# Optimization experiments

Measured on AMD Instinct MI355X. Metric: run time of the kernel, lower is better.

Reference implementation:

```python
import math
import jax
import jax.numpy as jnp
from jax import lax

D_MODEL = 2048
BATCH = 2
SEQ = 4096
DEPTH = 4

SSM_GROUPS = 32
SSM_CH = 16
SSM_STATE = 64
SSM_WIDTH = SSM_GROUPS * SSM_CH
SSM_DT_MIN = 1e-3
SSM_DT_MAX = 1e-1
DN_HEADS = 6
DN_HEAD_DIM = 128
DN_WIDTH = DN_HEADS * DN_HEAD_DIM
DN_CONV = 4
DN_CHUNK = 64
ATTN_HEADS = 6
ATTN_HEAD_DIM = 128
ATTN_WIDTH = ATTN_HEADS * ATTN_HEAD_DIM
DILATED_PAIRS = ((128, 1), (512, 4), (2048, 16))
ATTN_BLOCK = 128
N_BUCKETS = 32
REL_MAX_DIST = 2048
D_MIX = SSM_WIDTH + DN_WIDTH + ATTN_WIDTH
IN_SPLITS = (SSM_WIDTH, ATTN_WIDTH, ATTN_WIDTH, ATTN_WIDTH, 3 * DN_WIDTH, DN_WIDTH, DN_HEADS, DN_HEADS)
N_IN_COLS = SSM_WIDTH + 3 * ATTN_WIDTH + 4 * DN_WIDTH + 2 * DN_HEADS
D_FF = 5632
NORM_EPS = 1e-6
NEG_INF = -1e30


def rms_norm(x, gain):
    xf = x.astype(jnp.float32)
    y = xf * lax.rsqrt(jnp.mean(xf * xf, axis=-1, keepdims=True) + NORM_EPS)
    return (y * gain.astype(jnp.float32)).astype(x.dtype)


def l2_normalize(x):
    return x * lax.rsqrt(jnp.sum(x * x, axis=-1, keepdims=True) + NORM_EPS)


def swiglu(h, w_gate, w_up, w_down):
    return (jax.nn.silu(h @ w_gate) * (h @ w_up)) @ w_down


def causal_depthwise_conv(x, w):
    k_width, channels = w.shape
    return lax.conv_general_dilated(x, w[:, None, :], window_strides=(1,), padding=((k_width - 1, 0),),
                                    dimension_numbers=('NWC', 'WIO', 'NWC'), feature_group_count=channels)


def s5_layer(u, lam_re, lam_im, b_re, b_im, c_re, c_im, d_skip, log_dt, glu_w, glu_b):
    bsz, seq, _ = u.shape
    f32 = jnp.float32
    uf = u.astype(f32).reshape(bsz, seq, SSM_GROUPS, SSM_CH)
    lam = lax.complex(lam_re.astype(f32), lam_im.astype(f32))
    dt = jnp.exp(log_dt.astype(f32))[:, None]
    lam_bar = jnp.exp(lam * dt)
    b = lax.complex(b_re.astype(f32), b_im.astype(f32))
    b_bar = ((lam_bar - 1.0) / lam)[..., None] * b
    c = lax.complex(c_re.astype(f32), c_im.astype(f32))
    bu = jnp.einsum('gpc,bsgc->bsgp', b_bar, uf.astype(jnp.complex64))
    a = jnp.broadcast_to(lam_bar, bu.shape)

    def combine(e1, e2):
        a1, b1 = e1
        a2, b2 = e2
        return a1 * a2, a2 * b1 + b2

    _, states = lax.associative_scan(combine, (a, bu), axis=1)
    y = jnp.einsum('gcp,bsgp->bsgc', c, states).real + d_skip.astype(f32).reshape(SSM_GROUPS, SSM_CH) * uf
    y = jax.nn.gelu(y.reshape(bsz, seq, SSM_WIDTH))
    return y * jax.nn.sigmoid(y @ glu_w.astype(f32) + glu_b.astype(f32))


def to_chunks(t, chunk):
    bsz, seq, heads = t.shape[:3]
    t = t.reshape(bsz, seq // chunk, chunk, heads, *t.shape[3:])
    return jnp.moveaxis(t, 3, 1)


def gated_delta_rule(q, k, v, g, beta):
    bsz, seq, heads, dk = q.shape
    dv = v.shape[-1]
    q = to_chunks(q * dk ** -0.5, DN_CHUNK)
    k, v = to_chunks(k, DN_CHUNK), to_chunks(v, DN_CHUNK)
    g, beta = to_chunks(g, DN_CHUNK), to_chunks(beta, DN_CHUNK)
    gc = jnp.cumsum(g, axis=-1)
    idx = jnp.arange(DN_CHUNK)
    causal = idx[:, None] >= idx[None, :]
    strict = idx[:, None] > idx[None, :]
    decay = jnp.exp(jnp.where(causal, gc[..., :, None] - gc[..., None, :], NEG_INF))
    k_beta = k * beta[..., None]
    a_mat = jnp.where(strict, jnp.einsum('bhnck,bhnek->bhnce', k_beta, k) * decay, 0.0)
    eye = jnp.eye(DN_CHUNK, dtype=jnp.float32)
    t_inv = lax.linalg.triangular_solve(eye + a_mat, jnp.broadcast_to(eye, a_mat.shape),
                                        left_side=True, lower=True, unit_diagonal=True)
    u = jnp.einsum('bhnce,bhnev->bhncv', t_inv, v * beta[..., None])
    w = jnp.einsum('bhnce,bhnek->bhnck', t_inv, k_beta * jnp.exp(gc)[..., None])
    attn = jnp.einsum('bhnck,bhnek->bhnce', q, k) * decay
    q_dec = q * jnp.exp(gc)[..., None]
    k_tail = k * jnp.exp(gc[..., -1:] - gc)[..., None]
    chunk_decay = jnp.exp(gc[..., -1])
    xs = tuple(jnp.moveaxis(t, 2, 0) for t in (q_dec, k_tail, u, w, attn, chunk_decay))

    def step(state, inp):
        qd, kt, un, wn, an, dec = inp
        v_new = un - jnp.einsum('bhck,bhkv->bhcv', wn, state)
        o = jnp.einsum('bhck,bhkv->bhcv', qd, state) + jnp.einsum('bhce,bhev->bhcv', an, v_new)
        state = state * dec[..., None, None] + jnp.einsum('bhck,bhcv->bhkv', kt, v_new)
        return state, o

    state0 = jnp.zeros((bsz, heads, dk, dv), jnp.float32)
    _, o = lax.scan(step, state0, xs)
    o = jnp.moveaxis(o, 0, 2).reshape(bsz, heads, seq, dv)
    return jnp.swapaxes(o, 1, 2)


def t5_bucket(dist):
    max_exact = N_BUCKETS // 2
    d = jnp.maximum(dist, 1).astype(jnp.float32)
    large = max_exact + jnp.log(d / max_exact) / math.log(REL_MAX_DIST / max_exact) * (N_BUCKETS - max_exact)
    large = jnp.minimum(large.astype(jnp.int32), N_BUCKETS - 1)
    return jnp.where(dist < max_exact, dist, large)


def dilated_branch(q, k, v, rel_bias, window, dil):
    bsz, seq, heads, dh = q.shape
    blk = ATTN_BLOCK
    sub_len = seq // dil
    n_blocks = -(-sub_len // blk)
    sub_pad = n_blocks * blk

    def to_sub(t):
        t = t.astype(jnp.float32).reshape(bsz, sub_len, dil, heads, dh).transpose(0, 2, 1, 3, 4)
        return jnp.pad(t, ((0, 0), (0, 0), (0, sub_pad - sub_len), (0, 0), (0, 0)))

    def band(t):
        tp = jnp.pad(t, ((0, 0), (0, 0), (blk, 0), (0, 0), (0, 0)))
        prev = tp[:, :, :sub_pad].reshape(bsz, dil, n_blocks, blk, heads, dh)
        cur = tp[:, :, blk:].reshape(bsz, dil, n_blocks, blk, heads, dh)
        return jnp.concatenate([prev, cur], axis=3)

    qb = to_sub(q).reshape(bsz, dil, n_blocks, blk, heads, dh) * dh ** -0.5
    kb = band(to_sub(k))
    vb = band(to_sub(v))
    rel = blk + jnp.arange(blk)[:, None] - jnp.arange(2 * blk)[None, :]
    key_idx = jnp.arange(n_blocks)[:, None] * blk + jnp.arange(2 * blk)[None, :] - blk
    valid = ((rel >= 0) & (rel <= window // dil))[None] & (key_idx >= 0)[:, None, :]
    bias = jnp.moveaxis(rel_bias.astype(jnp.float32)[t5_bucket(jnp.maximum(rel, 0) * dil)], -1, 0)
    logits = jnp.einsum('bgnqhd,bgnkhd->bhgnqk', qb, kb) + bias[None, :, None, None]
    logits = jnp.where(valid[None, None, None], logits, NEG_INF)
    m = jnp.max(logits, axis=-1, keepdims=True)
    p = jnp.exp(logits - m)
    s = jnp.sum(p, axis=-1, keepdims=True)
    o = jnp.einsum('bhgnqk,bgnkhd->bgnqhd', p / s, vb)
    lse = (m + jnp.log(s))[..., 0].reshape(bsz, heads, dil, sub_pad)[..., :sub_len]
    o = o.reshape(bsz, dil, sub_pad, heads, dh)[:, :, :sub_len].transpose(0, 2, 1, 3, 4).reshape(bsz, seq, heads, dh)
    lse = lse.transpose(0, 3, 2, 1).reshape(bsz, seq, heads)
    return o, lse


def dilated_attention(q, k, v, rel_bias):
    outs, lses = [], []
    for window, dil in DILATED_PAIRS:
        o, lse = dilated_branch(q, k, v, rel_bias, window, dil)
        outs.append(o)
        lses.append(lse)
    weights = jax.nn.softmax(jnp.stack(lses, axis=0), axis=0)
    return jnp.einsum('gbsh,gbshd->bshd', weights, jnp.stack(outs, axis=0))


def hybrid_mixer(h, w_in, w_out, ssm_lambda_re, ssm_lambda_im, ssm_b_re, ssm_b_im, ssm_c_re, ssm_c_im,
                 ssm_d, ssm_log_dt, ssm_glu_w, ssm_glu_b, ssm_out_gain, dn_conv_w, dn_a_log, dn_dt_bias,
                 dn_norm_gain, attn_out_gain, rel_bias):
    bsz, seq, _ = h.shape
    f32 = jnp.float32
    proj = h @ w_in
    cuts = [sum(IN_SPLITS[:i + 1]) for i in range(len(IN_SPLITS) - 1)]
    u_ssm, a_q, a_k, a_v, dn_qkv, dn_z, dn_a, dn_b = jnp.split(proj, cuts, axis=-1)

    y_ssm = rms_norm(s5_layer(u_ssm, ssm_lambda_re, ssm_lambda_im, ssm_b_re, ssm_b_im, ssm_c_re, ssm_c_im,
                              ssm_d, ssm_log_dt, ssm_glu_w, ssm_glu_b), ssm_out_gain)

    qkv = jax.nn.silu(causal_depthwise_conv(dn_qkv, dn_conv_w)).astype(f32)
    d_q, d_k, d_v = [t.reshape(bsz, seq, DN_HEADS, DN_HEAD_DIM) for t in jnp.split(qkv, 3, axis=-1)]
    d_q, d_k = l2_normalize(d_q), l2_normalize(d_k)
    beta = jax.nn.sigmoid(dn_b.astype(f32))
    g = -jnp.exp(dn_a_log.astype(f32)) * jax.nn.softplus(dn_a.astype(f32) + dn_dt_bias.astype(f32))
    o_dn = gated_delta_rule(d_q, d_k, d_v, g, beta)
    o_dn = rms_norm(o_dn, dn_norm_gain) * jax.nn.silu(dn_z.astype(f32).reshape(bsz, seq, DN_HEADS, DN_HEAD_DIM))
    y_dn = o_dn.reshape(bsz, seq, DN_WIDTH)

    at_q, at_k, at_v = [t.reshape(bsz, seq, ATTN_HEADS, ATTN_HEAD_DIM) for t in (a_q, a_k, a_v)]
    o_at = dilated_attention(at_q, at_k, at_v, rel_bias).reshape(bsz, seq, ATTN_WIDTH)
    y_at = rms_norm(o_at, attn_out_gain)

    mix = jnp.concatenate([y_ssm.astype(h.dtype), y_dn.astype(h.dtype), y_at.astype(h.dtype)], axis=-1)
    return mix @ w_out


def setup_inputs(seed: int = 0) -> dict:
    key = jax.random.key(seed)
    ks = jax.random.split(key, 24)
    f32 = jnp.float32

    def nrm(k, shape, scale):
        return scale * jax.random.normal(k, shape, f32)

    x = jax.random.normal(ks[0], (BATCH, SEQ, D_MODEL), f32)
    norm_gains = 1.0 + nrm(ks[1], (DEPTH, 6, D_MODEL), 0.05)
    ffn_w_gate = nrm(ks[2], (DEPTH, 2, D_MODEL, D_FF), D_MODEL ** -0.5)
    ffn_w_up = nrm(ks[3], (DEPTH, 2, D_MODEL, D_FF), D_MODEL ** -0.5)
    ffn_w_down = nrm(ks[4], (DEPTH, 2, D_FF, D_MODEL), D_FF ** -0.5)
    w_in = nrm(ks[5], (DEPTH, D_MODEL, N_IN_COLS), D_MODEL ** -0.5)
    w_out = nrm(ks[6], (DEPTH, D_MIX, D_MODEL), D_MIX ** -0.5)
    n_idx = jnp.arange(SSM_STATE, dtype=f32)
    ssm_lambda_re = -0.5 + nrm(ks[7], (DEPTH, SSM_GROUPS, SSM_STATE), 0.01)
    ssm_lambda_im = math.pi * n_idx + nrm(ks[8], (DEPTH, SSM_GROUPS, SSM_STATE), 0.01)
# ... rest of the reference not shown
```

## Files before the change

### kernel.hip

```cpp
#include <hip/hip_runtime.h>
#include <cstdio>
#include <cstdint>
namespace pg8 {
#define PG8_LAS __attribute__((address_space(3)))
typedef unsigned short bf16_t;
typedef short bf16x8 __attribute__((ext_vector_type(8)));
typedef float f32x4 __attribute__((ext_vector_type(4)));
typedef unsigned u32x4 __attribute__((ext_vector_type(4)));
constexpr int BM = 256, BK = 64, HALF = 128, HTB = HALF * BK * 2  , STAGE_BYTES = 8 * HTB, NXCD = 8, WGM = 8;

__host__ __device__ __forceinline__ int lds_byte(int r, int c) { const int st = (r >> 4) * 2 + (c >> 5), rr = r & 15, cc = c & 31, ob = rr * 64 + cc * 2; return st * 1024 + (ob ^ (((ob >> 9) & 1) << 5)); }
__host__ __device__ __forceinline__ void stage_rc(int b, int& R, int& C) { const int st = b / 1024, sb = b % 1024, swz = sb ^ (((sb >> 9) & 1) << 5); R = (st >> 1) * 16 + swz / 64; C = (st & 1) * 32 + (swz % 64) / 2; }
__host__ __device__ __forceinline__ int perm32(int rho) { const int n = rho >> 4, i = rho & 15; return 8 * (i >> 2) + 4 * n + (i & 3); }

struct Unit { int pm, pn; };
struct Gemm { const bf16_t* A; const bf16_t* Bt; int M, N, K; };

struct StaticOrder {
    int nM, nN, nwg, G, c;
    __host__ __device__ void init(int M, int N, int G_, int c_) { nM = M / BM; nN = N / BM; nwg = nM * nN; G = G_; c = c_; }
    __host__ __device__ bool next(int i, Unit& u) const {
        const long L = (long)i * G + c; if (L >= nwg) return false;
        int wgid = (int)L; { const int q = nwg / NXCD, r = nwg % NXCD, xcd = wgid % NXCD, off = wgid / NXCD; wgid = (xcd < r ? xcd * (q + 1) : r * (q + 1) + (xcd - r) * q) + off; }
        const int nig = WGM * nN, gid = wgid / nig, fm = gid * WGM, gsz = (nM - fm) < WGM ? (nM - fm) : WGM;
// ... 278 lines not shown
            else XB_SPIN(xb_ld(&bar[XB_TOPGEN]) == tg, bar);
            __builtin_amdgcn_fence(__ATOMIC_ACQUIRE, "agent");
            xb_add(&bar[XB_XGEN(b.x)], 1u);
            asm volatile("s_waitcnt vmcnt(0)" ::: "memory");
        } else {
            XB_SPIN(xb_ld(&bar[XB_XGEN(b.x)]) == gen, bar);
            __builtin_amdgcn_fence(__ATOMIC_ACQUIRE, "agent");
            asm volatile("s_waitcnt vmcnt(0)" ::: "memory");
        }
    }
    __syncthreads();
}

struct Args { const float* in[24]; float* out; unsigned char* ws; int ph_lo, ph_hi; };
__device__ __forceinline__ float shx(int lane, float v, int o) { return __int_as_float(__builtin_amdgcn_ds_bpermute((lane ^ o) << 2, __float_as_int(v))); }
__device__ __forceinline__ float wave_sum(int lane, float v) {
#pragma unroll
    for (int o = 1; o < 64; o <<= 1) v += shx(lane, v, o);
    return v;
}
__device__ __forceinline__ float wave_max(int lane, float v) {
#pragma unroll
    for (int o = 1; o < 64; o <<= 1) v = fmaxf(v, shx(lane, v, o));
    return v;
}
__device__ __forceinline__ unsigned pk2(float lo, float hi) { return pg8::cvt_pk_bf16(lo, hi); }
__device__ __forceinline__ f32x4 zero_acc() { float z = 0.f; asm volatile("" : "+v"(z)); return (f32x4){z, z, z, z}; }
__device__ __forceinline__ float bf_lo(unsigned w) { return __uint_as_float(w << 16); }
__device__ __forceinline__ float bf_hi(unsigned w) { return __uint_as_float(w & 0xffff0000u); }
__device__ __forceinline__ float sigmoidf_(float x) { return 1.0f / (1.0f + expf(-x)); }
__device__ __forceinline__ float siluf_(float x) { return x / (1.0f + expf(-x)); }
#define LDS_WAIT() asm volatile("s_waitcnt lgkmcnt(0)" ::: "memory")

__device__ __forceinline__ void transpose_item(const float* W, int ldw, int k0, int ns0, int nvalid, bf16_t* WT, int K, int nd0, LAS float* scr, int lane, bool vec4) {
    if (vec4) { const int c4 = lane & 7, kr = lane >> 3;
#pragma unroll
        for (int i = 0; i < 8; ++i) { const int kk = 8 * i + kr; const f32x4 v = *(const f32x4*)(W + (size_t)(k0 + kk) * ldw + ns0 + 4 * c4);
            scr[kk * 33 + 4 * c4] = v.x; scr[kk * 33 + 4 * c4 + 1] = v.y; scr[kk * 33 + 4 * c4 + 2] = v.z; scr[kk * 33 + 4 * c4 + 3] = v.w; } }
    else { const int c = lane & 31;
#pragma unroll 8
        for (int i = 0; i < 32; ++i) { const int kk = 2 * i + (lane >> 5); scr[kk * 33 + c] = (c < nvalid) ? W[(size_t)(k0 + kk) * ldw + ns0 + c] : 0.f; } }
    LDS_WAIT(); asm volatile("" ::: "memory");
    const int c8 = lane & 7;
#pragma unroll
    for (int j = 0; j < 4; ++j) { const int n = (lane >> 3) + 8 * j; const LAS float* s = scr + (8 * c8) * 33 + n;
        u32x4 o; o.x = pk2(s[0 * 33], s[1 * 33]); o.y = pk2(s[2 * 33], s[3 * 33]); o.z = pk2(s[4 * 33], s[5 * 33]); o.w = pk2(s[6 * 33], s[7 * 33]);
        *(u32x4*)(WT + (size_t)(nd0 + n) * K + k0 + 8 * c8) = o; }
    LDS_WAIT(); asm volatile("" ::: "memory");
}
__device__ __forceinline__ void rmsnorm_row_bf16(const float* xrow, const float* gain, bf16_t* orow, int lane) {
    f32x4 v[8]; float ss = 0.f;
#pragma unroll
    for (int j = 0; j < 8; ++j) { v[j] = ((const f32x4*)xrow)[lane + 64 * j]; ss += (v[j].x * v[j].x + v[j].y * v[j].y) + (v[j].z * v[j].z + v[j].w * v[j].w); }
    const float r = rsqrtf(wave_sum(lane, ss) * (1.f / D) + EPS);
#pragma unroll
    for (int j = 0; j < 8; ++j) { const f32x4 g = ((const f32x4*)gain)[lane + 64 * j]; u32x2 w; w.x = pk2(v[j].x * r * g.x, v[j].y * r * g.y); w.y = pk2(v[j].z * r * g.z, v[j].w * r * g.w);
        ((u32x2*)orow)[lane + 64 * j] = w; }
}
constexpr int CV_GU = 2 * 352 * 32, CV_D = 2 * 64 * 88, CV_IN = 192 * 32, CV_OUT = 64 * 32, CV_GLU = 16 * 8, CV_ITEMS = CV_GU + CV_D + CV_IN + CV_OUT + CV_GLU;
__device__ __forceinline__ void convert_item(const Args& a, unsigned char* ws, int L, int it, LAS float* scr, int lane) {
    int r = it;
    if (r < CV_GU) { const int mi = L * 2 + r / (352 * 32), q = r % (352 * 32), kb = q / 352, ng = q % 352, nd0 = 32 * ng, pn = nd0 >> 8, wi = nd0 & 255, bj = wi >> 7, i = wi & 127;
        const float* W = (bj ? a.in[I_WU] : a.in[I_WG]) + (size_t)mi * D * DFF;
        transpose_item(W, DFF, 64 * kb, 128 * pn + i, 32, (bf16_t*)(ws + WS_WGU) + (size_t)mi * NGU * D, D, nd0, scr, lane, true); return; }
    r -= CV_GU;
    if (r < CV_D) { const int mi = L * 2 + r / (64 * 88), q = r % (64 * 88), kb = q / 64, ng = q % 64;
        transpose_item(a.in[I_WD] + (size_t)mi * DFF * D, D, 64 * kb, 32 * ng, 32, (bf16_t*)(ws + WS_WD) + (size_t)mi * D * DFF, DFF, 32 * ng, scr, lane, true); return; }
    r -= CV_D;
    if (r < CV_IN) { const int kb = r / 192, ng = r % 192; int nv = NIN - 32 * ng; nv = nv > 32 ? 32 : (nv < 0 ? 0 : nv);
        transpose_item(a.in[I_WIN] + (size_t)L * D * NIN, NIN, 64 * kb, 32 * ng, nv, (bf16_t*)(ws + WS_WIN) + (size_t)L * NINP * D, D, 32 * ng, scr, lane, nv == 32); return; }
    r -= CV_IN;
    if (r < CV_OUT) { const int kb = r / 64, ng = r % 64;
        transpose_item(a.in[I_WOUT] + (size_t)L * D * D, D, 64 * kb, 32 * ng, 32, (bf16_t*)(ws + WS_WOUT) + (size_t)L * D * D, D, 32 * ng, scr, lane, true); return; }
    r -= CV_OUT;
    { const int kb = r / 16, ng = r % 16;
        transpose_item(a.in[I_GLUW] + (size_t)L * 512 * 512, 512, 64 * kb, 32 * ng, 32, (bf16_t*)(ws + WS_WGLU) + (size_t)L * 512 * 512, 512, 32 * ng, scr, lane, true); }
}
__device__ __forceinline__ void p0_prologue(const Args& a, unsigned char* ws, LAS unsigned char* lds, int blk, int G, int tid) {
    const int lane = tid & 63, wave = __builtin_amdgcn_readfirstlane(tid >> 6), gw = blk * NWAVES + wave, ngw = G * NWAVES;
    LAS float* scr = (LAS float*)(lds + wave * 16384);
    for (int it = gw; it < CV_ITEMS; it += ngw) convert_item(a, ws, 0, it, scr, lane);
    for (int m = gw; m < M; m += ngw) rmsnorm_row_bf16(a.in[I_X] + (size_t)m * D, a.in[I_GAINS], (bf16_t*)(ws + WS_H) + (size_t)m * D, lane);
}
constexpr int CW_Q = 8192, CW_DONE = 8192 + 64 * 8;
__device__ __forceinline__ void conv_slot(const Args& a, unsigned char* ws, int L, int slot, unsigned target, LAS unsigned char* lds, volatile LAS unsigned* MISC, int tid) {
    if (L >= DEPTH) return;
    const int lane = tid & 63, wave = __builtin_amdgcn_readfirstlane(tid >> 6);
    unsigned* q = (unsigned*)(ws + WS_CTL) + CW_Q + 64 * L; unsigned* dn = (unsigned*)(ws + WS_CTL) + CW_DONE + 64 * slot;
    LAS float* scr = (LAS float*)(lds + wave * 16384);
    __syncthreads();
    if (target && tid == 0) __hip_atomic_fetch_add(dn, 1u, __ATOMIC_RELAXED, __HIP_MEMORY_SCOPE_AGENT);
    for (;;) {
        if (tid == 0) { unsigned base = 0xffffffffu;
            if (!target || __hip_atomic_load(dn, __ATOMIC_RELAXED, __HIP_MEMORY_SCOPE_AGENT) < target) base = __hip_atomic_fetch_add(q, 8u, __ATOMIC_RELAXED, __HIP_MEMORY_SCOPE_AGENT);
            MISC[16] = base; }
        __syncthreads();
        const unsigned base = MISC[16];
        __syncthreads();
        if (base >= (unsigned)CV_ITEMS) break;
        const int it = (int)base + wave;
        if (it < CV_ITEMS) convert_item(a, ws, L, it, scr, lane);
    }
}

__device__ __forceinline__ void bf8_to_f32(const u32x4 w, float (&o)[8]) { o[0] = bf_lo(w.x); o[1] = bf_hi(w.x); o[2] = bf_lo(w.y); o[3] = bf_hi(w.y); o[4] = bf_lo(w.z); o[5] = bf_hi(w.z); o[6] = bf_lo(w.w); o[7] = bf_hi(w.w); }
template <bool SRC_F32, bool DST_F32>
__device__ __forceinline__ void thin_phase(const void* xsrc, void* xdst, const bf16_t* y, const float* gpost, float scale, const float* gpre, bf16_t* h, int blk, int G, int tid) {
    const int lane = tid & 63, wave = __builtin_amdgcn_readfirstlane(tid >> 6), gw = blk * NWAVES + wave, ngw = G * NWAVES;
    for (int m = gw; m < M; m += ngw) {
        float yv[4][8], xv[4][8]; float ss = 0.f;
#pragma unroll
        for (int j = 0; j < 4; ++j) { bf8_to_f32(((const u32x4*)(y + (size_t)m * D))[lane + 64 * j], yv[j]);
            if (SRC_F32) { const f32x4 a0 = ((const f32x4*)((const float*)xsrc + (size_t)m * D))[(lane + 64 * j) * 2], a1 = ((const f32x4*)((const float*)xsrc + (size_t)m * D))[(lane + 64 * j) * 2 + 1];
                xv[j][0] = a0.x; xv[j][1] = a0.y; xv[j][2] = a0.z; xv[j][3] = a0.w; xv[j][4] = a1.x; xv[j][5] = a1.y; xv[j][6] = a1.z; xv[j][7] = a1.w; }
            else bf8_to_f32(((const u32x4*)((const bf16_t*)xsrc + (size_t)m * D))[lane + 64 * j], xv[j]);
#pragma unroll
            for (int i = 0; i < 8; ++i) ss += yv[j][i] * yv[j][i]; }
        const float r1 = rsqrtf(wave_sum(lane, ss) * (1.f / D) + EPS) * scale; float s2 = 0.f;
#pragma unroll
        for (int j = 0; j < 4; ++j) { const f32x4 g0 = ((const f32x4*)gpost)[(lane + 64 * j) * 2], g1 = ((const f32x4*)gpost)[(lane + 64 * j) * 2 + 1]; const float gg[8] = {g0.x, g0.y, g0.z, g0.w, g1.x, g1.y, g1.z, g1.w};
#pragma unroll
            for (int i = 0; i < 8; ++i) { xv[j][i] += yv[j][i] * r1 * gg[i]; s2 += xv[j][i] * xv[j][i]; }
            if (DST_F32) { ((f32x4*)((float*)xdst + (size_t)m * D))[(lane + 64 * j) * 2] = (f32x4){xv[j][0], xv[j][1], xv[j][2], xv[j][3]}; ((f32x4*)((float*)xdst + (size_t)m * D))[(lane + 64 * j) * 2 + 1] = (f32x4){xv[j][4], xv[j][5], xv[j][6], xv[j][7]}; }
            else { u32x4 w; w.x = pk2(xv[j][0], xv[j][1]); w.y = pk2(xv[j][2], xv[j][3]); w.z = pk2(xv[j][4], xv[j][5]); w.w = pk2(xv[j][6], xv[j][7]); ((u32x4*)((bf16_t*)xdst + (size_t)m * D))[lane + 64 * j] = w; } }
        if (h) { const float r2 = rsqrtf(wave_sum(lane, s2) * (1.f / D) + EPS);
#pragma unroll
            for (int j = 0; j < 4; ++j) { const f32x4 g0 = ((const f32x4*)gpre)[(lane + 64 * j) * 2], g1 = ((const f32x4*)gpre)[(lane + 64 * j) * 2 + 1];
                u32x4 w; w.x = pk2(xv[j][0] * r2 * g0.x, xv[j][1] * r2 * g0.y); w.y = pk2(xv[j][2] * r2 * g0.z, xv[j][3] * r2 * g0.w); w.z = pk2(xv[j][4] * r2 * g1.x, xv[j][5] * r2 * g1.y); w.w = pk2(xv[j][6] * r2 * g1.z, xv[j][7] * r2 * g1.w);
                ((u32x4*)(h + (size_t)m * D))[lane + 64 * j] = w; } }
    }
}

__device__ __forceinline__ void ssm_lambda(const Args& a, int l, int g, int p, float& ar, float& ai, float& cr, float& ci) {
    const float lr = a.in[I_LRE][(l * 32 + g) * 64 + p], li = a.in[I_LIM][(l * 32 + g) * 64 + p], dt = expf(a.in[I_LOGDT][l * 32 + g]);
// ... 138 lines not shown
        red[0] = 0.f;
#pragma unroll
        for (int e = 0; e < 8; ++e) red[0] += v[e] * v[e];
#pragma unroll
        for (int h = 0; h < 6; ++h) red[1 + h] = od[h].x * od[h].x + od[h].y * od[h].y;
        float oa[6][2]; red[7] = 0.f;
#pragma unroll
        for (int h = 0; h < 6; ++h) { const float mx = fmaxf(ls[h][0], fmaxf(ls[h][1], ls[h][2])); const float w0 = __expf(ls[h][0] - mx), w1 = __expf(ls[h][1] - mx), w2 = __expf(ls[h][2] - mx), inv = 1.f / (w0 + w1 + w2);
            oa[h][0] = (w0 * bf_lo(aw[h][0]) + w1 * bf_lo(aw[h][1]) + w2 * bf_lo(aw[h][2])) * inv; oa[h][1] = (w0 * bf_hi(aw[h][0]) + w1 * bf_hi(aw[h][1]) + w2 * bf_hi(aw[h][2])) * inv;
            red[7] += oa[h][0] * oa[h][0] + oa[h][1] * oa[h][1]; }
#pragma unroll
        for (int o = 1; o < 64; o <<= 1) {
#pragma unroll
            for (int i = 0; i < 8; ++i) red[i] += shx(lane, red[i], o); }
        { const float r = rsqrtf(red[0] * (1.f / 512.f) + EPS); const f32x4* gp = (const f32x4*)(sg + 8 * lane); const f32x4 g0 = gp[0], g1 = gp[1];
          u32x4 w; w.x = pk2(v[0] * r * g0.x, v[1] * r * g0.y); w.y = pk2(v[2] * r * g0.z, v[3] * r * g0.w); w.z = pk2(v[4] * r * g1.x, v[5] * r * g1.y); w.w = pk2(v[6] * r * g1.z, v[7] * r * g1.w);
          *(u32x4*)(MIX + (size_t)m * D + 8 * lane) = w; }
        { const f32x2 g = *(const f32x2*)(dng + 2 * lane);
#pragma unroll
          for (int h = 0; h < 6; ++h) { const float r = rsqrtf(red[1 + h] * (1.f / 128.f) + EPS);
              *(unsigned*)(MIX + (size_t)m * D + 512 + h * 128 + 2 * lane) = pk2(od[h].x * r * g.x * siluf_(bf_lo(zw[h])), od[h].y * r * g.y * siluf_(bf_hi(zw[h]))); } }
        { const float r = rsqrtf(red[7] * (1.f / 768.f) + EPS);
#pragma unroll
          for (int h = 0; h < 6; ++h) { const f32x2 g = *(const f32x2*)(atg + h * 128 + 2 * lane);
              *(unsigned*)(MIX + (size_t)m * D + 1280 + h * 128 + 2 * lane) = pk2(oa[h][0] * r * g.x, oa[h][1] * r * g.y); } }
    }
}

typedef pg8::StaticOrder GemmOrder;
typedef short bf16x8 __attribute__((ext_vector_type(8)));
__device__ __forceinline__ int kperm(int k) { return (k & ~31) + 8 * ((k & 15) >> 2) + 4 * ((k >> 4) & 1) + (k & 3); }
__device__ __forceinline__ bf16x8 pack8(const f32x4 a, const f32x4 b) { u32x4 w; w.x = pk2(a[0], a[1]); w.y = pk2(a[2], a[3]); w.z = pk2(b[0], b[1]); w.w = pk2(b[2], b[3]); return __builtin_bit_cast(bf16x8, w); }
constexpr int DP_KS = 0, DP_VS = 33024, DP_QS = 66048, DP_KB = 99072, DP_QB = 117504, DP_MISC = 135936, DP_ATL = 137216, DP_AP = 68;
__device__ __forceinline__ void dn_chunk_prep(const Args& a, unsigned char* ws, int l, int unit, LAS unsigned char* lds, int tid) {
    const int lane = tid & 63, wave = __builtin_amdgcn_readfirstlane(tid >> 6), q4 = lane >> 4, fr = lane & 15;
    const bf16_t* proj = (const bf16_t*)(ws + WS_PROJ);
    const int bh = unit >> 6, n = unit & 63, b = bh / 6, h = bh % 6, t0 = n * 64; const size_t row0 = (size_t)b * SEQ + t0;
    LAS float* ks = (LAS float*)(lds + DP_KS); LAS float* vs = (LAS float*)(lds + DP_VS); LAS float* qs = (LAS float*)(lds + DP_QS);
    LAS unsigned char* kb = lds + DP_KB; LAS unsigned char* qb = lds + DP_QB; LAS float* gcs = (LAS float*)(lds + DP_MISC); LAS float* bes = gcs + 64; LAS float* egs = gcs + 128;
    bf16_t* WN = (bf16_t*)(ws + WS_DWN) + (size_t)unit * 8192; bf16_t* QD = (bf16_t*)(ws + WS_DQD) + (size_t)unit * 8192; bf16_t* KT = (bf16_t*)(ws + WS_DKT) + (size_t)unit * 8192;
    bf16_t* AT = (bf16_t*)(ws + WS_DAT) + (size_t)unit * 4096; float* UD = (float*)(ws + WS_DUD) + (size_t)unit * 8192; float* CD = (float*)(ws + WS_DCD);
    const float* cw = a.in[I_CONVW] + (size_t)l * 4 * 2304;
    __syncthreads();
    { const int d2 = tid & 63, c0 = 8 * (tid >> 6); unsigned xin[3][11]; float wv[3][4][2];
#pragma unroll
      for (int w3 = 0; w3 < 3; ++w3) { const int chn = w3 * 768 + h * 128 + 2 * d2;
#pragma unroll
          for (int i = 0; i < 4; ++i) { const f32x2 w2 = *(const f32x2*)(cw + i * 2304 + chn); wv[w3][i][0] = w2.x; wv[w3][i][1] = w2.y; }
#pragma unroll
          for (int i = 0; i < 11; ++i) xin[w3][i] = (t0 + c0 - 3 + i >= 0) ? *(const unsigned*)(proj + (row0 + c0 - 3 + i) * NINP + PC_DQKV + chn) : 0u; }
#pragma unroll
      for (int w3 = 0; w3 < 3; ++w3) { LAS float* dst = w3 == 0 ? qs : (w3 == 1 ? ks : vs);
#pragma unroll
          for (int c = 0; c < 8; ++c) {
              const float a0 = wv[w3][0][0] * bf_lo(xin[w3][c]) + wv[w3][1][0] * bf_lo(xin[w3][c + 1]) + wv[w3][2][0] * bf_lo(xin[w3][c + 2]) + wv[w3][3][0] * bf_lo(xin[w3][c + 3]);
              const float a1 = wv[w3][0][1] * bf_hi(xin[w3][c]) + wv[w3][1][1] * bf_hi(xin[w3][c + 1]) + wv[w3][2][1] * bf_hi(xin[w3][c + 2]) + wv[w3][3][1] * bf_hi(xin[w3][c + 3]);
              dst[(c0 + c) * 129 + 2 * d2] = a0 * __builtin_amdgcn_rcpf(1.0f + __builtin_amdgcn_exp2f(-1.44269504089f * a0));
              dst[(c0 + c) * 129 + 2 * d2 + 1] = a1 * __builtin_amdgcn_rcpf(1.0f + __builtin_amdgcn_exp2f(-1.44269504089f * a1)); } } }
    if (wave == 0) { const size_t row = row0 + lane; const float av = __uint_as_float((unsigned)proj[row * NINP + PC_DA + h] << 16), bv = __uint_as_float((unsigned)proj[row * NINP + PC_DB + h] << 16);
        const float x = av + a.in[I_DTB][l * 6 + h]; const float sp = fmaxf(x, 0.f) + log1pf(expf(-fabsf(x))); float g = -expf(a.in[I_ALOG][l * 6 + h]) * sp;
#pragma unroll
        for (int o = 1; o < 64; o <<= 1) { const float t = __int_as_float(__builtin_amdgcn_ds_bpermute(((lane - o) & 63) << 2, __float_as_int(g))); if (lane >= o) g += t; }
        gcs[lane] = g; bes[lane] = sigmoidf_(bv); egs[lane] = expf(g); if (lane == 63) CD[unit] = expf(g); }
    __syncthreads();
    { const int c = wave * 8 + (lane >> 3), sg = lane & 7; float qv[16], kv[16]; float sq = 0.f, sk = 0.f;
#pragma unroll
      for (int i = 0; i < 16; ++i) { qv[i] = qs[c * 129 + 16 * sg + i]; kv[i] = ks[c * 129 + 16 * sg + i]; sq += qv[i] * qv[i]; sk += kv[i] * kv[i]; }
#pragma unroll
      for (int o = 1; o < 8; o <<= 1) { sq += shx(lane, sq, o); sk += shx(lane, sk, o); }
      const float qsc = rsqrtf(sq + EPS) * 0.08838834764831845f, ksc = rsqrtf(sk + EPS);
#pragma unroll
      for (int i = 0; i < 16; ++i) { qv[i] *= qsc; kv[i] *= ksc; qs[c * 129 + 16 * sg + i] = qv[i]; ks[c * 129 + 16 * sg + i] = kv[i]; }
      u32x4 w0, w1; w0.x = pk2(qv[0], qv[1]); w0.y = pk2(qv[2], qv[3]); w0.z = pk2(qv[4], qv[5]); w0.w = pk2(qv[6], qv[7]); w1.x = pk2(qv[8], qv[9]); w1.y = pk2(qv[10], qv[11]); w1.z = pk2(qv[12], qv[13]); w1.w = pk2(qv[14], qv[15]);
      *(LAS u32x4*)(qb + c * 288 + sg * 32) = w0; *(LAS u32x4*)(qb + c * 288 + sg * 32 + 16) = w1;
      w0.x = pk2(kv[0], kv[1]); w0.y = pk2(kv[2], kv[3]); w0.z = pk2(kv[4], kv[5]); w0.w = pk2(kv[6], kv[7]); w1.x = pk2(kv[8], kv[9]); w1.y = pk2(kv[10], kv[11]); w1.z = pk2(kv[12], kv[13]); w1.w = pk2(kv[14], kv[15]);
      *(LAS u32x4*)(kb + c * 288 + sg * 32) = w0; *(LAS u32x4*)(kb + c * 288 + sg * 32 + 16) = w1; }
    __syncthreads();
    { const float gl = gcs[63];
      for (int it = 0; it < 16; ++it) { const int idx = it * NTHR + tid, c = idx >> 7, d = idx & 127;
          const int p = d, blk32 = p & ~31, pp = p & 31, qq = pp >> 3, jj = pp & 7, dk = blk32 + ((jj < 4) ? 4 * qq + jj : 16 + 4 * qq + (jj - 4));
          QD[c * 128 + p] = (bf16_t)(pk2(qs[c * 129 + dk] * egs[c], 0.f) & 0xffffu); }
      for (int it = 0; it < 16; ++it) { const int idx = it * NTHR + tid, dk = idx >> 6, p = idx & 63;
          const int blk32 = p & ~31, pp = p & 31, qq = pp >> 3, jj = pp & 7, c = blk32 + ((jj < 4) ? 4 * qq + jj : 16 + 4 * qq + (jj - 4));
          KT[dk * 64 + p] = (bf16_t)(pk2(ks[c * 129 + dk] * expf(gl - gcs[c]), 0.f) & 0xffffu); } }
    __syncthreads();
    LAS float* Am = qs;
    for (int job = wave; job < 32; job += NWAVES) { const int kind = job >> 4, ti = (job >> 2) & 3, tj = job & 3;
        f32x4 acc = zero_acc();
        if (ti >= tj) { const LAS unsigned char* ab = (kind ? qb : kb) + (16 * ti + fr) * 288 + q4 * 16; const LAS unsigned char* bb = kb + (16 * tj + fr) * 288 + q4 * 16;
#pragma unroll
            for (int k4 = 0; k4 < 4; ++k4) acc = __builtin_amdgcn_mfma_f32_16x16x32_bf16(*(const LAS bf16x8*)(ab + k4 * 64), *(const LAS bf16x8*)(bb + k4 * 64), acc, 0, 0, 0); }
        const int e = 16 * tj + fr; const float ge = gcs[e];
#pragma unroll
        for (int r = 0; r < 4; ++r) { const int c = 16 * ti + 4 * q4 + r; const float dec = expf(fminf(gcs[c] - ge, 0.f));
            if (kind == 0) { Am[c * DP_AP + e] = (c > e) ? bes[c] * acc[r] * dec : 0.f; }
            else { *(LAS bf16_t*)(lds + DP_ATL + c * 144 + kperm(e) * 2) = (bf16_t)(pk2((c >= e) ? acc[r] * dec : 0.f, 0.f) & 0xffffu); } } }
    __syncthreads();
    { const int c = tid >> 3, pc = tid & 7; *(u32x4*)(AT + c * 64 + pc * 8) = *(const LAS u32x4*)(lds + DP_ATL + c * 144 + pc * 16); }
    if (tid < 256) { const int col = tid & 127; const bool isw = tid >= 128; float x[64]; int zoff = 0; asm volatile("" : "+v"(zoff));
        const LAS float* Amv = Am + zoff;
#pragma unroll
        for (int c = 0; c < 64; ++c) x[c] = isw ? ks[c * 129 + col] * bes[c] * egs[c] : vs[c * 129 + col] * bes[c];
#pragma unroll
        for (int c = 1; c < 64; ++c) { float s0 = x[c], s1 = 0.f, s2 = 0.f, s3 = 0.f;
#pragma unroll
            for (int e4 = 0; e4 < (c + 3) / 4; ++e4) { const f32x4 av = *(const LAS f32x4*)(Amv + c * DP_AP + 4 * e4);
                if (4 * e4 + 0 < c) s0 -= av[0] * x[4 * e4 + 0]; if (4 * e4 + 1 < c) s1 -= av[1] * x[4 * e4 + 1];
                if (4 * e4 + 2 < c) s2 -= av[2] * x[4 * e4 + 2]; if (4 * e4 + 3 < c) s3 -= av[3] * x[4 * e4 + 3]; }
            x[c] = (s0 + s1) + (s2 + s3); }
        if (!isw) { const int s8 = col >> 4, f = col & 15;
#pragma unroll
            for (int mt = 0; mt < 4; ++mt)
#pragma unroll
                for (int qq = 0; qq < 4; ++qq) *(f32x4*)(UD + ((size_t)((s8 * 4 + mt) * 64 + qq * 16 + f)) * 4) = (f32x4){x[16 * mt + 4 * qq], x[16 * mt + 4 * qq + 1], x[16 * mt + 4 * qq + 2], x[16 * mt + 4 * qq + 3]}; }
        else { const int p = kperm(col);
#pragma unroll
            for (int c = 0; c < 64; ++c) *(LAS bf16_t*)(kb + c * 288 + p * 2) = (bf16_t)(pk2(-x[c], 0.f) & 0xffffu); } }
    __syncthreads();
#pragma unroll
    for (int i = 0; i < 2; ++i) { const int pi = tid + NTHR * i, c = pi >> 4, pc = pi & 15; *(u32x4*)(WN + c * 128 + pc * 8) = *(const LAS u32x4*)(kb + c * 288 + pc * 16); }
}
constexpr int DS2_WN = 0, DS2_KT = 18432, DS2_BYTES = 38912;
__device__ __forceinline__ void dn_scan_wg2(unsigned char* ws, int bh, int half, LAS unsigned char* lds, int tid) {
    const int lane = tid & 63, wv = __builtin_amdgcn_readfirstlane(tid >> 6), s8 = half * 4 + (wv & 3), q4 = lane >> 4, fr = lane & 15; const bool cw = wv < 4;
    const f32x4 z4 = {0.f, 0.f, 0.f, 0.f};
    f32x4 S[8]; bf16x8 Sb[4];
#pragma unroll
    for (int i = 0; i < 8; ++i) S[i] = z4;
#pragma unroll
    for (int i = 0; i < 4; ++i) Sb[i] = pack8(z4, z4);
    const int r16a = tid >> 4, pc16 = tid & 15, r8a = tid >> 3, pc8 = tid & 7;
    const unsigned char* gWN = ws + WS_DWN + (size_t)bh * 64 * 16384; const unsigned char* gKT = ws + WS_DKT + (size_t)bh * 64 * 16384;
    const f32x4* gUD = (const f32x4*)(ws + WS_DUD) + ((size_t)bh * 64 * 8 + s8) * 256 + lane;
    bf16x8* gSS = (bf16x8*)(ws + WS_DSS) + ((size_t)bh * 64 * 8 + s8) * 256 + lane; bf16x8* gVN = (bf16x8*)(ws + WS_DVN) + ((size_t)bh * 64 * 8 + s8) * 128 + lane;
    u32x4 st[4]; f32x4 udn[4]; float decn;
    const float* gCD = (const float*)(ws + WS_DCD) + bh * 64;
#define DN_LOAD2(n_) do { const size_t o16 = (size_t)(n_) * 16384; \
        st[0] = *(const u32x4*)(gWN + o16 + r16a * 256 + pc16 * 16); st[1] = *(const u32x4*)(gWN + o16 + (r16a + 32) * 256 + pc16 * 16); \
        st[2] = *(const u32x4*)(gKT + o16 + r8a * 128 + pc8 * 16); st[3] = *(const u32x4*)(gKT + o16 + (r8a + 64) * 128 + pc8 * 16); \
        decn = gCD[n_]; \
        if (cw) { _Pragma("unroll") for (int mt = 0; mt < 4; ++mt) udn[mt] = gUD[(size_t)(n_) * 2048 + mt * 64]; } } while (0)
    DN_LOAD2(0);
// ... 254 lines not shown
```

Baseline: 6.780 ms.

## Software-pipeline weight conversion loads and restructure DeltaNet chunk prep stores

Weight transpose/convert items are split into decode, load and finish steps so the global loads for the next item are issued before the current item is written. The dynamic conversion queue now hands out batches of items per atomic fetch. In DeltaNet chunk prep, the QD/KT bf16 writes become vectorised 16-byte stores using precomputed exp(glast-g) factors. The triangular solve is rewritten as template-unrolled rows with batched LDS loads and scheduling barriers. The cost is more register pressure from the double-buffered loads and larger batch claims, which can unbalance work near the end of the queue.

```diff
diff --git a/kernel.hip b/kernel.hip
--- a/kernel.hip
+++ b/kernel.hip
@@ -334,20 +334,25 @@
 __device__ __forceinline__ float siluf_(float x) { return x / (1.0f + expf(-x)); }
 #define LDS_WAIT() asm volatile("s_waitcnt lgkmcnt(0)" ::: "memory")
 
-__device__ __forceinline__ void transpose_item(const float* W, int ldw, int k0, int ns0, int nvalid, bf16_t* WT, int K, int nd0, LAS float* scr, int lane, bool vec4) {
-    if (vec4) { const int c4 = lane & 7, kr = lane >> 3;
-#pragma unroll
-        for (int i = 0; i < 8; ++i) { const int kk = 8 * i + kr; const f32x4 v = *(const f32x4*)(W + (size_t)(k0 + kk) * ldw + ns0 + 4 * c4);
-            scr[kk * 33 + 4 * c4] = v.x; scr[kk * 33 + 4 * c4 + 1] = v.y; scr[kk * 33 + 4 * c4 + 2] = v.z; scr[kk * 33 + 4 * c4 + 3] = v.w; } }
+struct CvItem { const float* src; bf16_t* dst; int ldw, K, nvalid; };
+__device__ __forceinline__ void cv_load(const CvItem& d, f32x4 (&r)[8], int lane) {
+    if (d.nvalid == 32) { const int c4 = lane & 7, kr = lane >> 3;
+#pragma unroll
+        for (int i = 0; i < 8; ++i) r[i] = *(const f32x4*)(d.src + (size_t)(8 * i + kr) * d.ldw + 4 * c4); }
+}
+__device__ __forceinline__ void cv_finish(const CvItem& d, const f32x4 (&r)[8], LAS float* scr, int lane) {
+    if (d.nvalid == 32) { const int c4 = lane & 7, kr = lane >> 3;
+#pragma unroll
+        for (int i = 0; i < 8; ++i) { const int kk = 8 * i + kr; scr[kk * 33 + 4 * c4] = r[i].x; scr[kk * 33 + 4 * c4 + 1] = r[i].y; scr[kk * 33 + 4 * c4 + 2] = r[i].z; scr[kk * 33 + 4 * c4 + 3] = r[i].w; } }
     else { const int c = lane & 31;
 #pragma unroll 8
-        for (int i = 0; i < 32; ++i) { const int kk = 2 * i + (lane >> 5); scr[kk * 33 + c] = (c < nvalid) ? W[(size_t)(k0 + kk) * ldw + ns0 + c] : 0.f; } }
+        for (int i = 0; i < 32; ++i) { const int kk = 2 * i + (lane >> 5); scr[kk * 33 + c] = (c < d.nvalid) ? d.src[(size_t)kk * d.ldw + c] : 0.f; } }
     LDS_WAIT(); asm volatile("" ::: "memory");
     const int c8 = lane & 7;
 #pragma unroll
     for (int j = 0; j < 4; ++j) { const int n = (lane >> 3) + 8 * j; const LAS float* s = scr + (8 * c8) * 33 + n;
         u32x4 o; o.x = pk2(s[0 * 33], s[1 * 33]); o.y = pk2(s[2 * 33], s[3 * 33]); o.z = pk2(s[4 * 33], s[5 * 33]); o.w = pk2(s[6 * 33], s[7 * 33]);
-        *(u32x4*)(WT + (size_t)(nd0 + n) * K + k0 + 8 * c8) = o; }
+        *(u32x4*)(d.dst + (size_t)n * d.K + 8 * c8) = o; }
     LDS_WAIT(); asm volatile("" ::: "memory");
 }
 __device__ __forceinline__ void rmsnorm_row_bf16(const float* xrow, const float* gain, bf16_t* orow, int lane) {
@@ -360,28 +365,47 @@
         ((u32x2*)orow)[lane + 64 * j] = w; }
 }
 constexpr int CV_GU = 2 * 352 * 32, CV_D = 2 * 64 * 88, CV_IN = 192 * 32, CV_OUT = 64 * 32, CV_GLU = 16 * 8, CV_ITEMS = CV_GU + CV_D + CV_IN + CV_OUT + CV_GLU;
-__device__ __forceinline__ void convert_item(const Args& a, unsigned char* ws, int L, int it, LAS float* scr, int lane) {
-    int r = it;
+__device__ __forceinline__ CvItem cv_decode(const Args& a, unsigned char* ws, int L, int it) {
+    int r = it; CvItem d;
     if (r < CV_GU) { const int mi = L * 2 + r / (352 * 32), q = r % (352 * 32), kb = q / 352, ng = q % 352, nd0 = 32 * ng, pn = nd0 >> 8, wi = nd0 & 255, bj = wi >> 7, i = wi & 127;
-        const float* W = (bj ? a.in[I_WU] : a.in[I_WG]) + (size_t)mi * D * DFF;
-        transpose_item(W, DFF, 64 * kb, 128 * pn + i, 32, (bf16_t*)(ws + WS_WGU) + (size_t)mi * NGU * D, D, nd0, scr, lane, true); return; }
+        d.src = (bj ? a.in[I_WU] : a.in[I_WG]) + (size_t)mi * D * DFF + (size_t)(64 * kb) * DFF + 128 * pn + i; d.ldw = DFF; d.nvalid = 32;
+        d.dst = (bf16_t*)(ws + WS_WGU) + (size_t)mi * NGU * D + (size_t)nd0 * D + 64 * kb; d.K = D; return d; }
     r -= CV_GU;
     if (r < CV_D) { const int mi = L * 2 + r / (64 * 88), q = r % (64 * 88), kb = q / 64, ng = q % 64;
-        transpose_item(a.in[I_WD] + (size_t)mi * DFF * D, D, 64 * kb, 32 * ng, 32, (bf16_t*)(ws + WS_WD) + (size_t)mi * D * DFF, DFF, 32 * ng, scr, lane, true); return; }
+        d.src = a.in[I_WD] + (size_t)mi * DFF * D + (size_t)(64 * kb) * D + 32 * ng; d.ldw = D; d.nvalid = 32;
+        d.dst = (bf16_t*)(ws + WS_WD) + (size_t)mi * D * DFF + (size_t)(32 * ng) * DFF + 64 * kb; d.K = DFF; return d; }
     r -= CV_D;
     if (r < CV_IN) { const int kb = r / 192, ng = r % 192; int nv = NIN - 32 * ng; nv = nv > 32 ? 32 : (nv < 0 ? 0 : nv);
-        transpose_item(a.in[I_WIN] + (size_t)L * D * NIN, NIN, 64 * kb, 32 * ng, nv, (bf16_t*)(ws + WS_WIN) + (size_t)L * NINP * D, D, 32 * ng, scr, lane, nv == 32); return; }
+        d.src = a.in[I_WIN] + (size_t)L * D * NIN + (size_t)(64 * kb) * NIN + 32 * ng; d.ldw = NIN; d.nvalid = nv;
+        d.dst = (bf16_t*)(ws + WS_WIN) + (size_t)L * NINP * D + (size_t)(32 * ng) * D + 64 * kb; d.K = D; return d; }
     r -= CV_IN;
     if (r < CV_OUT) { const int kb = r / 64, ng = r % 64;
-        transpose_item(a.in[I_WOUT] + (size_t)L * D * D, D, 64 * kb, 32 * ng, 32, (bf16_t*)(ws + WS_WOUT) + (size_t)L * D * D, D, 32 * ng, scr, lane, true); return; }
+        d.src = a.in[I_WOUT] + (size_t)L * D * D + (size_t)(64 * kb) * D + 32 * ng; d.ldw = D; d.nvalid = 32;
+        d.dst = (bf16_t*)(ws + WS_WOUT) + (size_t)L * D * D + (size_t)(32 * ng) * D + 64 * kb; d.K = D; return d; }
     r -= CV_OUT;
     { const int kb = r / 16, ng = r % 16;
-        transpose_item(a.in[I_GLUW] + (size_t)L * 512 * 512, 512, 64 * kb, 32 * ng, 32, (bf16_t*)(ws + WS_WGLU) + (size_t)L * 512 * 512, 512, 32 * ng, scr, lane, true); }
+        d.src = a.in[I_GLUW] + (size_t)L * 512 * 512 + (size_t)(64 * kb) * 512 + 32 * ng; d.ldw = 512; d.nvalid = 32;
+        d.dst = (bf16_t*)(ws + WS_WGLU) + (size_t)L * 512 * 512 + (size_t)(32 * ng) * 512 + 64 * kb; d.K = 512; return d; }
+}
+__device__ __forceinline__ void cv_run(const Args& a, unsigned char* ws, int L, int first, int stride, int count, LAS float* scr, int lane) {
+    if (count <= 0 || first >= CV_ITEMS) return;
+    CvItem cur = cv_decode(a, ws, L, first); f32x4 r0[8], r1[8];
+    cv_load(cur, r0, lane);
+    for (int j = 0; j < count; ++j) {
+        const int nit = first + (j + 1) * stride; const bool more = (j + 1 < count) && (nit < CV_ITEMS);
+        CvItem nx = cur;
+        if (more) { nx = cv_decode(a, ws, L, nit); cv_load(nx, r1, lane); }
+        cv_finish(cur, r0, scr, lane);
+        if (!more) break;
+        cur = nx;
+#pragma unroll
+        for (int i = 0; i < 8; ++i) r0[i] = r1[i];
+    }
 }
 __device__ __forceinline__ void p0_prologue(const Args& a, unsigned char* ws, LAS unsigned char* lds, int blk, int G, int tid) {
     const int lane = tid & 63, wave = __builtin_amdgcn_readfirstlane(tid >> 6), gw = blk * NWAVES + wave, ngw = G * NWAVES;
     LAS float* scr = (LAS float*)(lds + wave * 16384);
-    for (int it = gw; it < CV_ITEMS; it += ngw) convert_item(a, ws, 0, it, scr, lane);
+    cv_run(a, ws, 0, gw, ngw, (CV_ITEMS + ngw - 1) / ngw, scr, lane);
     for (int m = gw; m < M; m += ngw) rmsnorm_row_bf16(a.in[I_X] + (size_t)m * D, a.in[I_GAINS], (bf16_t*)(ws + WS_H) + (size_t)m * D, lane);
 }
 constexpr int CW_Q = 8192, CW_DONE = 8192 + 64 * 8;
@@ -392,16 +416,16 @@
     LAS float* scr = (LAS float*)(lds + wave * 16384);
     __syncthreads();
     if (target && tid == 0) __hip_atomic_fetch_add(dn, 1u, __ATOMIC_RELAXED, __HIP_MEMORY_SCOPE_AGENT);
+    const unsigned nb = target ? 2u : 8u;
     for (;;) {
         if (tid == 0) { unsigned base = 0xffffffffu;
-            if (!target || __hip_atomic_load(dn, __ATOMIC_RELAXED, __HIP_MEMORY_SCOPE_AGENT) < target) base = __hip_atomic_fetch_add(q, 8u, __ATOMIC_RELAXED, __HIP_MEMORY_SCOPE_AGENT);
+            if (!target || __hip_atomic_load(dn, __ATOMIC_RELAXED, __HIP_MEMORY_SCOPE_AGENT) < target) base = __hip_atomic_fetch_add(q, 8u * nb, __ATOMIC_RELAXED, __HIP_MEMORY_SCOPE_AGENT);
             MISC[16] = base; }
         __syncthreads();
         const unsigned base = MISC[16];
         __syncthreads();
         if (base >= (unsigned)CV_ITEMS) break;
-        const int it = (int)base + wave;
-        if (it < CV_ITEMS) convert_item(a, ws, L, it, scr, lane);
+        cv_run(a, ws, L, (int)base + wave, 8, (int)nb, scr, lane);
     }
 }
 
@@ -606,12 +630,31 @@
 __device__ __forceinline__ int kperm(int k) { return (k & ~31) + 8 * ((k & 15) >> 2) + 4 * ((k >> 4) & 1) + (k & 3); }
 __device__ __forceinline__ bf16x8 pack8(const f32x4 a, const f32x4 b) { u32x4 w; w.x = pk2(a[0], a[1]); w.y = pk2(a[2], a[3]); w.z = pk2(b[0], b[1]); w.w = pk2(b[2], b[3]); return __builtin_bit_cast(bf16x8, w); }
 constexpr int DP_KS = 0, DP_VS = 33024, DP_QS = 66048, DP_KB = 99072, DP_QB = 117504, DP_MISC = 135936, DP_ATL = 137216, DP_AP = 68;
-__device__ __forceinline__ void dn_chunk_prep(const Args& a, unsigned char* ws, int l, int unit, LAS unsigned char* lds, int tid) {
+template <int C, int E0> __device__ __forceinline__ void dn_solve_batch(const LAS float* Amv, const float (&x)[64], float& s0, float& s1, float& s2, float& s3) {
+    constexpr int NP = (C + 3) / 4, NB = (NP - E0) < 8 ? (NP - E0) : 8;
+    if constexpr (NB > 0) { f32x4 av[NB];
+#pragma unroll
+        for (int i = 0; i < NB; ++i) av[i] = *(const LAS f32x4*)(Amv + C * DP_AP + 4 * (E0 + i));
+        __builtin_amdgcn_sched_barrier(0);
+#pragma unroll
+        for (int i = 0; i < NB; ++i) { constexpr int dummy = 0; (void)dummy; const int e4 = E0 + i;
+            if (4 * e4 + 0 < C) s0 -= av[i][0] * x[4 * e4 + 0]; if (4 * e4 + 1 < C) s1 -= av[i][1] * x[4 * e4 + 1];
+            if (4 * e4 + 2 < C) s2 -= av[i][2] * x[4 * e4 + 2]; if (4 * e4 + 3 < C) s3 -= av[i][3] * x[4 * e4 + 3]; }
+        __builtin_amdgcn_sched_barrier(0); }
+}
+template <int C> __device__ __forceinline__ void dn_solve_rows(const LAS float* Amv, float (&x)[64]) {
+    if constexpr (C < 64) { float s0 = x[C], s1 = 0.f, s2 = 0.f, s3 = 0.f;
+        dn_solve_batch<C, 0>(Amv, x, s0, s1, s2, s3); dn_solve_batch<C, 8>(Amv, x, s0, s1, s2, s3);
+        x[C] = (s0 + s1) + (s2 + s3);
+        dn_solve_rows<C + 1>(Amv, x); }
+}
+__device__ __forceinline__ void dn_chunk_prep(const Args& a, unsigned char* ws, int l, int unit, LAS unsigned char* lds, int tid_in) {
+    int tid = tid_in; asm volatile("" : "+v"(tid));
     const int lane = tid & 63, wave = __builtin_amdgcn_readfirstlane(tid >> 6), q4 = lane >> 4, fr = lane & 15;
     const bf16_t* proj = (const bf16_t*)(ws + WS_PROJ);
     const int bh = unit >> 6, n = unit & 63, b = bh / 6, h = bh % 6, t0 = n * 64; const size_t row0 = (size_t)b * SEQ + t0;
     LAS float* ks = (LAS float*)(lds + DP_KS); LAS float* vs = (LAS float*)(lds + DP_VS); LAS float* qs = (LAS float*)(lds + DP_QS);
-    LAS unsigned char* kb = lds + DP_KB; LAS unsigned char* qb = lds + DP_QB; LAS float* gcs = (LAS float*)(lds + DP_MISC); LAS float* bes = gcs + 64; LAS float* egs = gcs + 128;
+    LAS unsigned char* kb = lds + DP_KB; LAS unsigned char* qb = lds + DP_QB; LAS float* gcs = (LAS float*)(lds + DP_MISC); LAS float* bes = gcs + 64; LAS float* egs = gcs + 128; LAS float* eks = gcs + 192;
     bf16_t* WN = (bf16_t*)(ws + WS_DWN) + (size_t)unit * 8192; bf16_t* QD = (bf16_t*)(ws + WS_DQD) + (size_t)unit * 8192; bf16_t* KT = (bf16_t*)(ws + WS_DKT) + (size_t)unit * 8192;
     bf16_t* AT = (bf16_t*)(ws + WS_DAT) + (size_t)unit * 4096; float* UD = (float*)(ws + WS_DUD) + (size_t)unit * 8192; float* CD = (float*)(ws + WS_DCD);
     const float* cw = a.in[I_CONVW] + (size_t)l * 4 * 2304;
@@ -635,7 +678,8 @@
         const float x = av + a.in[I_DTB][l * 6 + h]; const float sp = fmaxf(x, 0.f) + log1pf(expf(-fabsf(x))); float g = -expf(a.in[I_ALOG][l * 6 + h]) * sp;
 #pragma unroll
         for (int o = 1; o < 64; o <<= 1) { const float t = __int_as_float(__builtin_amdgcn_ds_bpermute(((lane - o) & 63) << 2, __float_as_int(g))); if (lane >= o) g += t; }
-        gcs[lane] = g; bes[lane] = sigmoidf_(bv); egs[lane] = expf(g); if (lane == 63) CD[unit] = expf(g); }
+        const float glast = __int_as_float(__builtin_amdgcn_readlane(__float_as_int(g), 63));
+        gcs[lane] = g; bes[lane] = sigmoidf_(bv); egs[lane] = expf(g); eks[lane] = expf(glast - g); if (lane == 63) CD[unit] = expf(g); }
     __syncthreads();
     { const int c = wave * 8 + (lane >> 3), sg = lane & 7; float qv[16], kv[16]; float sq = 0.f, sk = 0.f;
 #pragma unroll
@@ -650,13 +694,18 @@
       w0.x = pk2(kv[0], kv[1]); w0.y = pk2(kv[2], kv[3]); w0.z = pk2(kv[4], kv[5]); w0.w = pk2(kv[6], kv[7]); w1.x = pk2(kv[8], kv[9]); w1.y = pk2(kv[10], kv[11]); w1.z = pk2(kv[12], kv[13]); w1.w = pk2(kv[14], kv[15]);
       *(LAS u32x4*)(kb + c * 288 + sg * 32) = w0; *(LAS u32x4*)(kb + c * 288 + sg * 32 + 16) = w1; }
     __syncthreads();
-    { const float gl = gcs[63];
-      for (int it = 0; it < 16; ++it) { const int idx = it * NTHR + tid, c = idx >> 7, d = idx & 127;
-          const int p = d, blk32 = p & ~31, pp = p & 31, qq = pp >> 3, jj = pp & 7, dk = blk32 + ((jj < 4) ? 4 * qq + jj : 16 + 4 * qq + (jj - 4));
-          QD[c * 128 + p] = (bf16_t)(pk2(qs[c * 129 + dk] * egs[c], 0.f) & 0xffffu); }
-      for (int it = 0; it < 16; ++it) { const int idx = it * NTHR + tid, dk = idx >> 6, p = idx & 63;
-          const int blk32 = p & ~31, pp = p & 31, qq = pp >> 3, jj = pp & 7, c = blk32 + ((jj < 4) ? 4 * qq + jj : 16 + 4 * qq + (jj - 4));
-          KT[dk * 64 + p] = (bf16_t)(pk2(ks[c * 129 + dk] * expf(gl - gcs[c]), 0.f) & 0xffffu); } }
+#pragma unroll
+    for (int i = 0; i < 2; ++i) { const int pi = tid + NTHR * i, c = pi >> 4, pc = pi & 15, s0 = (pc >> 2) * 32 + 4 * (pc & 3); float v[8];
+#pragma unroll
+        for (int j = 0; j < 4; ++j) { v[j] = qs[c * 129 + s0 + j]; v[4 + j] = qs[c * 129 + s0 + 16 + j]; }
+        const float sc = egs[c]; u32x4 w; w.x = pk2(v[0] * sc, v[1] * sc); w.y = pk2(v[2] * sc, v[3] * sc); w.z = pk2(v[4] * sc, v[5] * sc); w.w = pk2(v[6] * sc, v[7] * sc);
+        *(u32x4*)(QD + c * 128 + pc * 8) = w; }
+#pragma unroll
+    for (int i = 0; i < 2; ++i) { const int pi = tid + NTHR * i, dk = pi >> 3, pc = pi & 7, c0 = (pc >> 2) * 32 + 4 * (pc & 3); float v[8], e[8];
+#pragma unroll
+        for (int j = 0; j < 4; ++j) { v[j] = ks[(c0 + j) * 129 + dk]; v[4 + j] = ks[(c0 + 16 + j) * 129 + dk]; e[j] = eks[c0 + j]; e[4 + j] = eks[c0 + 16 + j]; }
+        u32x4 w; w.x = pk2(v[0] * e[0], v[1] * e[1]); w.y = pk2(v[2] * e[2], v[3] * e[3]); w.z = pk2(v[4] * e[4], v[5] * e[5]); w.w = pk2(v[6] * e[6], v[7] * e[7]);
+        *(u32x4*)(KT + dk * 64 + pc * 8) = w; }
     __syncthreads();
     LAS float* Am = qs;
     for (int job = wave; job < 32; job += NWAVES) { const int kind = job >> 4, ti = (job >> 2) & 3, tj = job & 3;
@@ -673,15 +722,16 @@
     { const int c = tid >> 3, pc = tid & 7; *(u32x4*)(AT + c * 64 + pc * 8) = *(const LAS u32x4*)(lds + DP_ATL + c * 144 + pc * 16); }
     if (tid < 256) { const int col = tid & 127; const bool isw = tid >= 128; float x[64]; int zoff = 0; asm volatile("" : "+v"(zoff));
         const LAS float* Amv = Am + zoff;
-#pragma unroll
-        for (int c = 0; c < 64; ++c) x[c] = isw ? ks[c * 129 + col] * bes[c] * egs[c] : vs[c * 129 + col] * bes[c];
-#pragma unroll
-        for (int c = 1; c < 64; ++c) { float s0 = x[c], s1 = 0.f, s2 = 0.f, s3 = 0.f;
-#pragma unroll
-            for (int e4 = 0; e4 < (c + 3) / 4; ++e4) { const f32x4 av = *(const LAS f32x4*)(Amv + c * DP_AP + 4 * e4);
-                if (4 * e4 + 0 < c) s0 -= av[0] * x[4 * e4 + 0]; if (4 * e4 + 1 < c) s1 -= av[1] * x[4 * e4 + 1];
-                if (4 * e4 + 2 < c) s2 -= av[2] * x[4 * e4 + 2]; if (4 * e4 + 3 < c) s3 -= av[3] * x[4 * e4 + 3]; }
-            x[c] = (s0 + s1) + (s2 + s3); }
+        { const LAS float* src = (isw ? ks : vs) + col; const LAS f32x4* b4p = (const LAS f32x4*)(bes + zoff); const LAS f32x4* e4p = (const LAS f32x4*)(egs + zoff);
+#pragma unroll
+          for (int c = 0; c < 64; ++c) x[c] = src[c * 129];
+#pragma unroll
+          for (int g4 = 0; g4 < 4; ++g4) { f32x4 b4[4], e4[4];
+#pragma unroll
+              for (int i = 0; i < 4; ++i) { b4[i] = b4p[4 * g4 + i]; e4[i] = e4p[4 * g4 + i]; }
+#pragma unroll
+              for (int c = 0; c < 16; ++c) x[16 * g4 + c] = x[16 * g4 + c] * b4[c >> 2][c & 3] * (isw ? e4[c >> 2][c & 3] : 1.0f); } }
+        dn_solve_rows<1>(Amv, x);
         if (!isw) { const int s8 = col >> 4, f = col & 15;
 #pragma unroll
             for (int mt = 0; mt < 4; ++mt)
```

Measured after the change: 6.492 ms, median of 2. 4.2% less time.
